# Optimization experiments

Measured on AMD Instinct MI355X. Metric: run time of the kernel, lower is better.

## Reference

```python
"""Hybrid decoder trunk: DEPTH layers, each a single pre-RMSNorm, adaLN-modulated mixer sub-layer with
parallel head groups (Hymba-style): one combined input projection feeds an RWKV-7 time-mixing group
(8 heads x 64, data-dependent decay, vector-valued in-context state update) and a DeepSeek-V3-style
multi-head latent attention group (8 heads, low-rank q / kv latents, decoupled shared rotary key).
Each group output is multiplied by a SiLU gate of the group width (taken from the same projection),
the groups are concatenated and mapped back by one output projection; a final RMSNorm closes the trunk.
Inputs: x (BATCH, SEQ, D_MODEL) f32, c (BATCH, D_MODEL) f32, positions (BATCH, SEQ) int32, weights.
Output: (BATCH, SEQ, D_MODEL).
"""
import jax, jax.numpy as jnp
from jax import lax

D_MODEL = 1024
BATCH = 8
SEQ = 4096
DEPTH = 4

MIX_WIDTH = D_MODEL
RWKV_WIDTH = MIX_WIDTH // 2
RWKV_HEAD = 64
RWKV_HEADS = RWKV_WIDTH // RWKV_HEAD
DECAY_LORA = 64
ICLR_LORA = 64
VMIX_LORA = 32
MLA_WIDTH = MIX_WIDTH - RWKV_WIDTH
MLA_V_HEAD = 64
MLA_HEADS = MLA_WIDTH // MLA_V_HEAD
MLA_NOPE = 64
MLA_ROPE = 32
Q_LORA = 384
KV_LORA = 256
ROPE_THETA = 10000.0
Q_BLOCK = 128
NORM_EPS = 1e-6
GN_EPS = 64e-5

SHIFT_WIDTH = 3 * RWKV_WIDTH + DECAY_LORA + ICLR_LORA
O_GR = SHIFT_WIDTH
O_CQ = O_GR + RWKV_WIDTH
O_CKV = O_CQ + Q_LORA
O_KR = O_CKV + KV_LORA
O_GM = O_KR + MLA_ROPE
IN_WIDTH = O_GM + MLA_WIDTH


def rms_norm(x, g, eps=NORM_EPS):
    xf = x.astype(jnp.float32)
    y = xf * lax.rsqrt(jnp.mean(xf * xf, axis=-1, keepdims=True) + eps)
    return (y * g.astype(jnp.float32)).astype(x.dtype)


def token_shift_lerp(p, mu):
    prev = jnp.pad(p[:, :-1], ((0, 0), (1, 0), (0, 0)))
    return p + (prev - p) * mu


def rope_tables(positions):
    inv = ROPE_THETA ** (-jnp.arange(0, MLA_ROPE, 2, dtype=jnp.float32) / MLA_ROPE)
    ang = positions.astype(jnp.float32)[..., None] * inv
    ang = jnp.concatenate([ang, ang], axis=-1)
    return jnp.cos(ang), jnp.sin(ang)


def apply_rope(x, cos, sin):
    x1, x2 = jnp.split(x, 2, axis=-1)
    rot = jnp.concatenate([-x2, x1], axis=-1)
    return (x.astype(jnp.float32) * cos + rot.astype(jnp.float32) * sin).astype(x.dtype)


def rwkv7_scan(r, w, k, v, kk, a):
    B, S, H, N = r.shape

    def step(state, inp):
        r_t, w_t, k_t, v_t, kk_t, a_t = inp
        sa = jnp.einsum('bhvk,bhk->bhv', state, kk_t)
        state = (state * w_t[:, :, None, :]
                 - sa[..., None] * (kk_t * a_t)[:, :, None, :]
                 + v_t[..., None] * k_t[:, :, None, :])
        y = jnp.einsum('bhvk,bhk->bhv', state, r_t)
        return state, y

    xs = tuple(jnp.moveaxis(t, 1, 0) for t in (r, w, k, v, kk, a))
    s0 = jnp.zeros((B, H, N, N), jnp.float32)
    _, ys = lax.scan(step, s0, xs)
    return jnp.moveaxis(ys, 0, 1)


def group_norm_heads(y, w, b):
    mean = jnp.mean(y, axis=-1, keepdims=True)
    var = jnp.mean(jnp.square(y - mean), axis=-1, keepdims=True)
    yn = (y - mean) * lax.rsqrt(var + GN_EPS)
    return (yn * w.reshape(RWKV_HEADS, RWKV_HEAD).astype(jnp.float32)
            + b.reshape(RWKV_HEADS, RWKV_HEAD).astype(jnp.float32))


def rwkv7_time_mix(p, p_vmix, v_first, mu, mu_v, w0, w_dec_up, a0, w_icl_up, v0, w_vmix_up,
                   k_k, k_a, r_k, lnx_w, lnx_b):
    B, S, _ = p.shape
    H, N = RWKV_HEADS, RWKV_HEAD
    ps = token_shift_lerp(p, mu)
    r, k, v, w_lo, a_lo = jnp.split(
        ps, [RWKV_WIDTH, 2 * RWKV_WIDTH, 3 * RWKV_WIDTH, 3 * RWKV_WIDTH + DECAY_LORA], axis=-1)
    w_log = -jax.nn.softplus(-(w0 + jnp.tanh(w_lo) @ w_dec_up)) - 0.5
    decay = jnp.exp(-jnp.exp(w_log.astype(jnp.float32)))
    a = jax.nn.sigmoid(a0 + a_lo @ w_icl_up)
    if v_first is None:
        v_first = v
    else:
        v_lo = token_shift_lerp(p_vmix, mu_v)
        v = v + (v_first - v) * jax.nn.sigmoid(v0 + v_lo @ w_vmix_up)

    def heads(t):
        return t.reshape(B, S, H, N).astype(jnp.float32)

    kk = heads(k * k_k)
    kk = kk / jnp.maximum(jnp.sqrt(jnp.sum(kk * kk, axis=-1, keepdims=True)), 1e-12)
    k = k * (1 + (a - 1) * k_a)
    rh, kh, vh, ah = heads(r), heads(k), heads(v), heads(a)
    y = rwkv7_scan(rh, heads(decay), kh, vh, kk, ah)
    y = group_norm_heads(y, lnx_w, lnx_b)
    y = y + jnp.sum(rh * kh * r_k.astype(jnp.float32), axis=-1, keepdims=True) * vh
    return y.reshape(B, S, RWKV_WIDTH).astype(p.dtype), v_first


def causal_block_attention(q_nope, q_rope, k_nope, k_rope, v):
    B, S, H, _ = q_nope.shape
    nb = S // Q_BLOCK
    scale = (MLA_NOPE + MLA_ROPE) ** -0.5
    qn = q_nope.reshape(B, nb, Q_BLOCK, H, MLA_NOPE).transpose(1, 0, 2, 3, 4)
    qr = q_rope.reshape(B, nb, Q_BLOCK, H, MLA_ROPE).transpose(1, 0, 2, 3, 4)
    key_idx = jnp.arange(S)

    def block(args):
        qn_b, qr_b, start = args
        s = (jnp.einsum('bqhd,bkhd->bhqk', qn_b, k_nope)
             + jnp.einsum('bqhd,bkd->bhqk', qr_b, k_rope)).astype(jnp.float32) * scale
        q_idx = start + jnp.arange(Q_BLOCK)
        s = jnp.where(key_idx[None, :] <= q_idx[:, None], s, -jnp.inf)
        prob = jax.nn.softmax(s, axis=-1).astype(v.dtype)
        return jnp.einsum('bhqk,bkhd->bqhd', prob, v)

    starts = jnp.arange(nb) * Q_BLOCK
    out = lax.map(block, (qn, qr, starts))
    return out.transpose(1, 0, 2, 3, 4).reshape(B, S, H, MLA_V_HEAD)


def mla_branch(c_q, c_kv, k_rope_in, cos, sin, q_norm_g, kv_norm_g, w_uq, w_ukv):
    B, S, _ = c_q.shape
    H = MLA_HEADS
    q = (rms_norm(c_q, q_norm_g) @ w_uq).reshape(B, S, H, MLA_NOPE + MLA_ROPE)
    q_nope = q[..., :MLA_NOPE]
    q_rope = apply_rope(q[..., MLA_NOPE:], cos[:, :, None, :], sin[:, :, None, :])
    kv = (rms_norm(c_kv, kv_norm_g) @ w_ukv).reshape(B, S, H, MLA_NOPE + MLA_V_HEAD)
    k_nope, v = kv[..., :MLA_NOPE], kv[..., MLA_NOPE:]
    k_rope = apply_rope(k_rope_in, cos, sin)
    y = causal_block_attention(q_nope, q_rope, k_nope, k_rope, v)
    return y.reshape(B, S, MLA_WIDTH)


def setup_inputs(seed: int = 0) -> dict:
    key = jax.random.key(seed)
    ks = iter(jax.random.split(key, 40))
    L, D, Lv = DEPTH, D_MODEL, DEPTH - 1

    def nrm(shape, s):
        return jax.random.normal(next(ks), shape, jnp.float32) * s

    def uni(shape, lo, hi):
        return jax.random.uniform(next(ks), shape, jnp.float32, lo, hi)

    return {
        'x': nrm((BATCH, SEQ, D), 1.0),
        'c': nrm((BATCH, D), 1.0),
        'positions': jnp.broadcast_to(jnp.arange(SEQ, dtype=jnp.int32), (BATCH, SEQ)),
        'norm_g': 1.0 + nrm((L, D), 0.02),
        'w_ada': nrm((L, D, 3 * D), 0.5 * D ** -0.5),
        'b_ada': nrm((L, 3 * D), 0.01),
        'w_in': nrm((L, D, IN_WIDTH), D ** -0.5),
        'w_vmix_down': nrm((Lv, D, VMIX_LORA), D ** -0.5),
        'mu_shift': uni((L, SHIFT_WIDTH), 0.0, 1.0),
        'mu_vmix': uni((Lv, VMIX_LORA), 0.0, 1.0),
        'w0': uni((L, RWKV_WIDTH), -6.5, -1.5),
        'w_decay_up': nrm((L, DECAY_LORA, RWKV_WIDTH), 0.1 * DECAY_LORA ** -0.5),
        'a0': nrm((L, RWKV_WIDTH), 0.1),
        'w_iclr_up': nrm((L, ICLR_LORA, RWKV_WIDTH), 0.3 * ICLR_LORA ** -0.5),
        'v0': 1.0 + nrm((Lv, RWKV_WIDTH), 0.1),
        'w_vmix_up': nrm((Lv, VMIX_LORA, RWKV_WIDTH), 0.3 * VMIX_LORA ** -0.5),
        'k_k': 0.85 + nrm((L, RWKV_WIDTH), 0.02),
        'k_a': 1.0 + nrm((L, RWKV_WIDTH), 0.02),
        'r_k': nrm((L, RWKV_HEADS, RWKV_HEAD), 0.1),
        'lnx_w': 1.0 + nrm((L, RWKV_WIDTH), 0.02),
        'lnx_b': nrm((L, RWKV_WIDTH), 0.01),
        'q_norm_g': 1.0 + nrm((L, Q_LORA), 0.02),
        'kv_norm_g': 1.0 + nrm((L, KV_LORA), 0.02),
        'w_uq': nrm((L, Q_LORA, MLA_HEADS * (MLA_NOPE + MLA_ROPE)), Q_LORA ** -0.5),
        'w_ukv': nrm((L, KV_LORA, MLA_HEADS * (MLA_NOPE + MLA_V_HEAD)), KV_LORA ** -0.5),
        'w_out': nrm((L, MIX_WIDTH, D), MIX_WIDTH ** -0.5),
        'final_g': 1.0 + nrm((D,), 0.02),
    }


def reference(x, c, positions, norm_g, w_ada, b_ada, w_in, w_vmix_down, mu_shift, mu_vmix,
              w0, w_decay_up, a0, w_iclr_up, v0, w_vmix_up, k_k, k_a, r_k, lnx_w, lnx_b,
              q_norm_g, kv_norm_g, w_uq, w_ukv, w_out, final_g):
    cos, sin = rope_tables(positions)
    c_act = jax.nn.silu(c)
    v_first = None
    for l in range(DEPTH):
        mod = c_act @ w_ada[l] + b_ada[l]
        shift, scale, gate = jnp.split(mod, 3, axis=-1)
        h = rms_norm(x, norm_g[l]) * (1 + scale[:, None, :]) + shift[:, None, :]
        if l == 0:
            proj = h @ w_in[0]
            p_vmix, mu_v, v0_l, w_vu = None, None, None, None
        else:
            proj = h @ jnp.concatenate([w_in[l], w_vmix_down[l - 1]], axis=1)
            p_vmix, mu_v, v0_l, w_vu = proj[..., IN_WIDTH:], mu_vmix[l - 1], v0[l - 1], w_vmix_up[l - 1]
        y_rwkv, v_first = rwkv7_time_mix(
            proj[..., :SHIFT_WIDTH], p_vmix, v_first, mu_shift[l], mu_v, w0[l], w_decay_up[l],
            a0[l], w_iclr_up[l], v0_l, w_vu, k_k[l], k_a[l], r_k[l], lnx_w[l], lnx_b[l])
        y_mla = mla_branch(proj[..., O_CQ:O_CKV], proj[..., O_CKV:O_KR], proj[..., O_KR:O_GM],
                           cos, sin, q_norm_g[l], kv_norm_g[l], w_uq[l], w_ukv[l])
        y = jnp.concatenate([y_rwkv * jax.nn.silu(proj[..., O_GR:O_CQ]),
                             y_mla * jax.nn.silu(proj[..., O_GM:IN_WIDTH])], axis=-1)
        x = x + gate[:, None, :] * (y @ w_out[l])
    return rms_norm(x, final_g)
```

## Files before the change

### kernel.hip

```cpp
#include <hip/hip_runtime.h>
#include <hip/hip_cooperative_groups.h>
#include <cstdio>
#include <cstdint>
namespace cg = cooperative_groups;
constexpr int REP_P1 = 1, REP_P2 = 1, REP_P3 = 1, REP_P4 = 1, REP_P5 = 1, REP_P6 = 1, REP_SYNC = 1, REP_P0 = 1;
#define GSYNC() do { for (int r_ = 0; r_ < REP_SYNC; ++r_) xcd_barrier(xb); } while (0)


typedef unsigned short bf16_t;
typedef short bf16x8 __attribute__((ext_vector_type(8)));
typedef float f32x4 __attribute__((ext_vector_type(4)));
typedef float f32x2 __attribute__((ext_vector_type(2)));
typedef unsigned u32x4 __attribute__((ext_vector_type(4)));
typedef unsigned u32x2 __attribute__((ext_vector_type(2)));
#define LAS __attribute__((address_space(3)))

constexpr int DM = 1024, NB = 8, SEQ = 4096, NT = NB * SEQ, TH = NT / 2, NL = 4;
constexpr int NP = 3456;
constexpr int O_GR = 1664, O_CQ = 2176, O_CKV = 2560, O_KR = 2816, O_GM = 2848, INW = 3360;
constexpr float QSCALE = 0.10206207261596577f * 1.4426950408889634f;

constexpr size_t al256(size_t x) { return (x + 255) & ~(size_t)255; }
constexpr size_t OFF_BAR = 0;
constexpr size_t OFF_CTRL = 16384;
// ... 400 lines not shown
                *(u32x4*)(Kh + (size_t)(rbase + tk) * 768 + hh * 96 + c * 8) = *(const u32x4*)(stg + tk * 144 + c * 16);
            }
        } else {
            const int bl = rbase >> 12, s0 = rbase & 4095;
            bf16_t* vb = Vt + ((size_t)(bl * 8 + hh) * 64) * 4096 + s0;
#pragma unroll
            for (int i = 0; i < 8; ++i) {
                const int q = lane + 64 * i, dv = q >> 3, c = q & 7;
                *(u32x4*)(vb + (size_t)dv * 4096 + c * 8) = *(const u32x4*)(stg + dv * 144 + c * 16);
            }
        }
        __syncthreads();
    }
};
struct EpiOut {
    const float* xold; float* xnew; const float* modl; int tgbase; float fac;
    __device__ __forceinline__ void operator()(const f32x4 (&acc)[4][4], int rbase, int cbase, int fr, int fq) const {
#pragma unroll
        for (int mi = 0; mi < 4; ++mi) {
            const int tg = tgbase + rbase + mi * 16 + fr; const float* gp = modl + (size_t)(tg >> 12) * 3072 + 2048;
#pragma unroll
            for (int ni = 0; ni < 4; ++ni) {
                const int col = cbase + ni * 16 + fq * 4;
                const f32x4 xo = *(const f32x4*)(xold + (size_t)tg * 1024 + col), gt = *(const f32x4*)(gp + col);
                *(f32x4*)(xnew + (size_t)tg * 1024 + col) = xo + gt * acc[mi][ni] * fac;
            }
        }
    }
};

struct PrepArgs {
    const bf16_t* proj; const float* mu; const float* muv; const bf16_t* wdec; const bf16_t* wicl; const bf16_t* wvm;
    const float *w0, *a0, *v0, *k_k, *k_a; const float *cs, *sn;
    bf16_t *sr, *sk, *sv, *skk, *skka; float* sw; bf16_t* vfirst; bf16_t* Kh; int layer; int tgbase;
};
__device__ __forceinline__ void lerp8(const bf16_t* cur, const bf16_t* prv, bool hp, const float* mu, float (&o)[8]) {
    const u32x4 c = *(const u32x4*)cur; u32x4 q = (u32x4){0u, 0u, 0u, 0u}; if (hp) q = *(const u32x4*)prv;
    const f32x4 m0 = *(const f32x4*)mu, m1 = *(const f32x4*)(mu + 4);
    const float cv[8] = {bf_lo(c.x), bf_hi(c.x), bf_lo(c.y), bf_hi(c.y), bf_lo(c.z), bf_hi(c.z), bf_lo(c.w), bf_hi(c.w)};
    const float pv[8] = {bf_lo(q.x), bf_hi(q.x), bf_lo(q.y), bf_hi(q.y), bf_lo(q.z), bf_hi(q.z), bf_lo(q.w), bf_hi(q.w)};
    const float mv[8] = {m0.x, m0.y, m0.z, m0.w, m1.x, m1.y, m1.z, m1.w};
#pragma unroll
    for (int j = 0; j < 8; ++j) o[j] = cv[j] + (pv[j] - cv[j]) * mv[j];
}
__device__ __forceinline__ f32x4 lerp4(const bf16_t* cur, const bf16_t* prv, bool hp, const float* mu) {
    const u32x2 c = *(const u32x2*)cur; u32x2 q = (u32x2){0u, 0u}; if (hp) q = *(const u32x2*)prv;
    const f32x4 m = *(const f32x4*)mu;
    const f32x4 cv = (f32x4){bf_lo(c.x), bf_hi(c.x), bf_lo(c.y), bf_hi(c.y)}, pv = (f32x4){bf_lo(q.x), bf_hi(q.x), bf_lo(q.y), bf_hi(q.y)};
    return cv + (pv - cv) * m;
}
__device__ __forceinline__ bf16x8 pack8(const float (&v)[8]) {
    u32x4 w; w.x = pk_bf16(v[0], v[1]); w.y = pk_bf16(v[2], v[3]); w.z = pk_bf16(v[4], v[5]); w.w = pk_bf16(v[6], v[7]);
    return __builtin_bit_cast(bf16x8, w);
}
__device__ __forceinline__ void store4(bf16_t* dst, const f32x4 v) { u32x2 w; w.x = pk_bf16(v.x, v.y); w.y = pk_bf16(v.z, v.w); *(u32x2*)dst = w; }

__device__ __forceinline__ void prep_tile(char* smem, const PrepArgs& a, int tile, int hg) {
    const int tid = otid(), lane = tid & 63, wid = tid >> 6, fr = lane & 15, fq = lane >> 4;
    const int tl = tile * 64 + wid * 16 + fr, tg = a.tgbase + tl;
    char* stg = smem + wid * 15872;
    const int tlw = tile * 64 + wid * 16;
    const bool hp = (tg & 4095) != 0;
    const bf16_t* pr = a.proj + (size_t)tl * NP; const bf16_t* pp = pr - NP;
    if (hg == 0) {
        const u32x2 u1 = *(const u32x2*)(pr + O_KR + fq * 4), u2 = *(const u32x2*)(pr + O_KR + 16 + fq * 4);
        const f32x4 x1 = (f32x4){bf_lo(u1.x), bf_hi(u1.x), bf_lo(u1.y), bf_hi(u1.y)}, x2 = (f32x4){bf_lo(u2.x), bf_hi(u2.x), bf_lo(u2.y), bf_hi(u2.y)};
        const f32x4 cc = *(const f32x4*)(a.cs + (size_t)tg * 16 + fq * 4), sv = *(const f32x4*)(a.sn + (size_t)tg * 16 + fq * 4);
// ... 20 lines not shown
    for (int hh = hg * 2; hh < hg * 2 + 2; ++hh) {
        float ss = 0.f;
#pragma unroll
        for (int nt = 0; nt < 4; ++nt) {
            const int ch = hh * 64 + nt * 16 + fq * 4;
            const f32x4 k4 = lerp4(pr + 512 + ch, pp + 512 + ch, hp, a.mu + 512 + ch);
            const f32x4 kr = k4 * *(const f32x4*)(a.k_k + ch);
            ss += kr.x * kr.x + kr.y * kr.y + kr.z * kr.z + kr.w * kr.w;
        }
        ss += __shfl_xor(ss, 16); ss += __shfl_xor(ss, 32);
        const float inv = 1.0f / fmaxf(sqrtf(ss), 1e-12f);
#pragma unroll
        for (int nt = 0; nt < 4; ++nt) {
            const int cb = hh * 64 + nt * 16, ch = cb + fq * 4;
            f32x4 accw = (f32x4){0.f, 0.f, 0.f, 0.f}, acca = accw, accv = accw;
#pragma unroll
            for (int ks = 0; ks < 2; ++ks) {
                const bf16x8 aw = *(const bf16x8*)(a.wdec + (size_t)(cb + fr) * 64 + ks * 32 + fq * 8);
                const bf16x8 ai = *(const bf16x8*)(a.wicl + (size_t)(cb + fr) * 64 + ks * 32 + fq * 8);
                accw = __builtin_amdgcn_mfma_f32_16x16x32_bf16(aw, bw[ks], accw, 0, 0, 0);
                acca = __builtin_amdgcn_mfma_f32_16x16x32_bf16(ai, ba[ks], acca, 0, 0, 0);
            }
            if (hasv) {
                const bf16x8 avm = *(const bf16x8*)(a.wvm + (size_t)(cb + fr) * 32 + fq * 8);
                accv = __builtin_amdgcn_mfma_f32_16x16x32_bf16(avm, bv, accv, 0, 0, 0);
            }
            const f32x4 r4 = lerp4(pr + ch, pp + ch, hp, a.mu + ch);
            const f32x4 k4 = lerp4(pr + 512 + ch, pp + 512 + ch, hp, a.mu + 512 + ch);
            f32x4 v4 = lerp4(pr + 1024 + ch, pp + 1024 + ch, hp, a.mu + 1024 + ch);
            const f32x4 w0v = *(const f32x4*)(a.w0 + ch), a0v = *(const f32x4*)(a.a0 + ch), kkv = *(const f32x4*)(a.k_k + ch), kav = *(const f32x4*)(a.k_a + ch);
            f32x4 dec, aa;
#pragma unroll
            for (int j = 0; j < 4; ++j) {
                dec[j] = __expf(-0.6065306597126334f * sigmoidf_(w0v[j] + accw[j]));
                aa[j] = sigmoidf_(a0v[j] + acca[j]);
            }
            if (hasv) {
                const f32x4 v0v = *(const f32x4*)(a.v0 + ch);
                const u32x2 uf = *(const u32x2*)(a.vfirst + (size_t)tg * 512 + ch);
                const f32x4 vf = (f32x4){bf_lo(uf.x), bf_hi(uf.x), bf_lo(uf.y), bf_hi(uf.y)};
#pragma unroll
                for (int j = 0; j < 4; ++j) v4[j] = v4[j] + (vf[j] - v4[j]) * sigmoidf_(v0v[j] + accv[j]);
            } else {
                store4(a.vfirst + (size_t)tg * 512 + ch, v4);
            }
            const f32x4 kk = k4 * kkv * inv;
            const f32x4 kp = k4 * ((aa - 1.0f) * kav + 1.0f);
            {
                const int so = fr * 144 + nt * 32 + fq * 8;
                store4((bf16_t*)(stg + so), r4); store4((bf16_t*)(stg + 2304 + so), kp); store4((bf16_t*)(stg + 4608 + so), v4);
                store4((bf16_t*)(stg + 6912 + so), kk); store4((bf16_t*)(stg + 9216 + so), kk * aa);
                *(f32x4*)(stg + 11520 + fr * 272 + nt * 64 + fq * 16) = dec;
            }
        }
        {
#pragma unroll
            for (int i = 0; i < 2; ++i) {
                const int q = lane + 64 * i, tk = q >> 3, c = q & 7;
                const size_t go = (size_t)(tlw + tk) * 512 + hh * 64 + c * 8; const int lo = tk * 144 + c * 16;
                *(u32x4*)(a.sr + go) = *(const u32x4*)(stg + lo); *(u32x4*)(a.sk + go) = *(const u32x4*)(stg + 2304 + lo); *(u32x4*)(a.sv + go) = *(const u32x4*)(stg + 4608 + lo);
                *(u32x4*)(a.skk + go) = *(const u32x4*)(stg + 6912 + lo); *(u32x4*)(a.skka + go) = *(const u32x4*)(stg + 9216 + lo);
            }
#pragma unroll
            for (int i = 0; i < 4; ++i) {
                const int q = lane + 64 * i, tk = q >> 4, c = q & 15;
                *(u32x4*)(a.sw + (size_t)(tlw + tk) * 512 + hh * 64 + c * 4) = *(const u32x4*)(stg + 11520 + tk * 272 + c * 16);
            }
        }
    }
    __syncthreads();
}

struct ScanArgs { const bf16_t *sr, *sk, *sv, *skk, *skka; const float* sw; float* yraw; float* zbuf; float* sfin; };
__device__ __forceinline__ void cvt_store8(float* dst, const u32x4 u) {
    *(f32x4*)dst = (f32x4){bf_lo(u.x), bf_hi(u.x), bf_lo(u.y), bf_hi(u.y)};
    *(f32x4*)(dst + 4) = (f32x4){bf_lo(u.z), bf_hi(u.z), bf_lo(u.w), bf_hi(u.w)};
}
__device__ __forceinline__ void scan_tile(char* smem, const ScanArgs& a, int mode, int bl, int hh, int g) {
    const int tid = otid(), lane = tid & 63, wid = tid >> 6, rl = lane >> 4, c = lane & 15;
    float* L = (float*)smem;
    float* ybuf = L + 2 * 5376;
    const size_t tokbase = (size_t)bl * 4096 + (mode ? 2048 : 0);
    const int colh = hh * 64, i0 = g * 16;
    const bf16_t* src0 = (tid < 128) ? a.skk : a.skka;
    const bf16_t* src1 = (tid < 128) ? a.sk : a.sr;
    const int rem = tid & 127, tokA = rem >> 3, chA = rem & 7;
    const size_t gofsA = (size_t)tokA * 512 + colh + chA * 8;
    const int ldsA0 = (1 + (tid >> 7)) * 1024 + tokA * 64 + chA * 8, ldsA1 = (3 + (tid >> 7)) * 1024 + tokA * 64 + chA * 8;
    const size_t gofsW = (size_t)(tid >> 4) * 512 + colh + (tid & 15) * 4;
    const int ldsW = (tid >> 4) * 64 + (tid & 15) * 4;
    const size_t gofsV = (size_t)((tid & 31) >> 1) * 512 + colh + i0 + (tid & 1) * 8;
    const int ldsV = 5120 + ((tid & 31) >> 1) * 16 + (tid & 1) * 8;
    const bool ldv = tid < 32 && mode != 2;
    f32x2 S01 = (f32x2){0.f, 0.f}, S23 = (f32x2){0.f, 0.f};
    if (mode == 2) { const int d = (i0 + wid * 4 + rl) - c * 4; S01.x = d == 0 ? 1.f : 0.f; S01.y = d == 1 ? 1.f : 0.f; S23.x = d == 2 ? 1.f : 0.f; S23.y = d == 3 ? 1.f : 0.f; }
    u32x4 qa, qb, qv = (u32x4){0u, 0u, 0u, 0u}; f32x4 qw;
    {
        const size_t tb = tokbase * 512;
        qa = *(const u32x4*)(src0 + tb + gofsA); qb = *(const u32x4*)(src1 + tb + gofsA); qw = *(const f32x4*)(a.sw + tb + gofsW);
// ... 152 lines not shown
            for (int dvt = 0; dvt < 4; ++dvt)
#pragma unroll
                for (int kb = 0; kb < 2; ++kb)
#pragma unroll
                    for (int qi = 0; qi < 2; ++qi) o[dvt][qi] = __builtin_amdgcn_mfma_f32_16x16x32_bf16(vfr[dvt][kb], pf[kb][qi], o[dvt][qi], 0, 0, 0);
        }
    };
#pragma unroll 1
    for (int j = 0; j < nkv; j += 2) {
        if (j + 2 < nkv) ATT_LOAD(rkB, rvB, j + 2);
        compute(j, smem);
        ATT_WRITE(rkA, rvA, 1);
        __syncthreads();
        if (j + 3 < nkv) ATT_LOAD(rkA, rvA, j + 3);
        compute(j + 1, smem + 23552);
        if (j + 2 < nkv) ATT_WRITE(rkB, rvB, 0);
        __syncthreads();
    }
#undef ATT_LOAD
#undef ATT_WRITE
#pragma unroll
    for (int qi = 0; qi < 2; ++qi) {
        float lt = lsum[qi]; lt += __shfl_xor(lt, 16); lt += __shfl_xor(lt, 32);
        const float inv = 1.0f / lt;
        const int tl = tok0 + qw0 + qi * 16 + fr;
#pragma unroll
        for (int dvt = 0; dvt < 4; ++dvt) {
            const int dv = dvt * 16 + fq * 4;
            const u32x2 gu = *(const u32x2*)(proj + (size_t)tl * NP + O_GM + hh * 64 + dv);
            const f32x4 gg = (f32x4){bf_lo(gu.x), bf_hi(gu.x), bf_lo(gu.y), bf_hi(gu.y)};
            f32x4 r;
#pragma unroll
            for (int jj = 0; jj < 4; ++jj) r[jj] = o[dvt][qi][jj] * inv * siluf_(gg[jj]);
            store4((bf16_t*)(smem + wid * 4608 + (qi * 16 + fr) * 144 + dv * 2), r);
        }
    }
#pragma unroll
    for (int i = 0; i < 4; ++i) {
        const int q = lane + 64 * i, row = q >> 3, c = q & 7;
        *(u32x4*)(ycat + (size_t)(tok0 + qw0 + row) * 1024 + 512 + hh * 64 + c * 8) = *(const u32x4*)(smem + wid * 4608 + row * 144 + c * 16);
    }
}

struct FinArgs { const float* yraw; const bf16_t *sr, *sk, *sv; const bf16_t* proj; const float *lnw, *lnb, *rk; bf16_t* ycat; const float* zbuf; const float* sfin; };
__device__ void rwkv_finalize(const FinArgs& a) {
    const int tid_ = otid(); const int lane = tid_ & 63, gw = blockIdx.x * 4 + (tid_ >> 6), nw = gridDim.x * 4;
    for (int u = gw; u < TH * 2; u += nw) {
        const int tl = u >> 1, ch = ((u & 1) * 4 + (lane >> 4)) * 64 + (lane & 15) * 4;
        f32x4 y = *(const f32x4*)(a.yraw + (size_t)tl * 512 + ch);
        const float mean = dpp_sum16(y.x + y.y + y.z + y.w) * (1.0f / 64.0f);
        const f32x4 d = y - mean;
        const float var = dpp_sum16(d.x * d.x + d.y * d.y + d.z * d.z + d.w * d.w) * (1.0f / 64.0f);
        const float rstd = rsqrtf(var + 64e-5f);
        const u32x2 ur = *(const u32x2*)(a.sr + (size_t)tl * 512 + ch), uk = *(const u32x2*)(a.sk + (size_t)tl * 512 + ch), uv = *(const u32x2*)(a.sv + (size_t)tl * 512 + ch);
        const f32x4 r4 = (f32x4){bf_lo(ur.x), bf_hi(ur.x), bf_lo(ur.y), bf_hi(ur.y)}, k4 = (f32x4){bf_lo(uk.x), bf_hi(uk.x), bf_lo(uk.y), bf_hi(uk.y)};
        const f32x4 v4 = (f32x4){bf_lo(uv.x), bf_hi(uv.x), bf_lo(uv.y), bf_hi(uv.y)};
        const f32x4 rkv = *(const f32x4*)(a.rk + ch), lw = *(const f32x4*)(a.lnw + ch), lb = *(const f32x4*)(a.lnb + ch);
        const f32x4 t = r4 * k4 * rkv;
        const float bon = dpp_sum16(t.x + t.y + t.z + t.w);
        const u32x2 gu = *(const u32x2*)(a.proj + (size_t)tl * NP + O_GR + ch);
        const f32x4 gg = (f32x4){bf_lo(gu.x), bf_hi(gu.x), bf_lo(gu.y), bf_hi(gu.y)};
        f32x4 o = d * rstd * lw + lb + v4 * bon;
#pragma unroll
        for (int j = 0; j < 4; ++j) o[j] *= siluf_(gg[j]);
        store4(a.ycat + (size_t)tl * 1024 + ch, o);
    }
}


struct CopArgs { const bf16_t *sr, *sk, *sv, *skk, *skka; const float* sw; char* cops; };
__device__ __forceinline__ float mm16(const float* A, float sa, float ia, const float* B, float sb, float ib, int t, int j) {
    float acc = 0.f;
#pragma unroll
    for (int i = 0; i < 16; ++i) { const float av = sa * A[t * 17 + i] + (i == t ? ia : 0.f); const float bv = sb * B[i * 17 + j] + (i == j ? ib : 0.f); acc += av * bv; }
    return acc;
}
__device__ __forceinline__ float mm16p(const float* A, const float* B, int t, int j) {
    float acc = 0.f;
#pragma unroll
    for (int q = 0; q < 4; ++q) {
        const f32x4 a4 = *(const f32x4*)(A + t * 20 + q * 4);
        acc += a4.x * B[(q * 4 + 0) * 20 + j] + a4.y * B[(q * 4 + 1) * 20 + j] + a4.z * B[(q * 4 + 2) * 20 + j] + a4.w * B[(q * 4 + 3) * 20 + j];
    }
    return acc;
}
__device__ __forceinline__ f32x4 unpk4(const u32x2 u) { return (f32x4){bf_lo(u.x), bf_hi(u.x), bf_lo(u.y), bf_hi(u.y)}; }
__device__ __forceinline__ bf16_t bf1(float x) { return (bf16_t)(pk_bf16(x, 0.f) & 0xffffu); }
struct CopIn { f32x4 w4; u32x2 ukk, uka, uk, ur, uv; };
__device__ __forceinline__ void cop_in_load(CopIn& r, const CopArgs& a, int unit, int t, int cq) {
    const int c = unit & 255, bh = unit >> 8;
    const size_t gofs = ((size_t)(bh >> 3) * 4096 + c * 16 + t) * 512 + (bh & 7) * 64 + cq * 4;
    r.w4 = *(const f32x4*)(a.sw + gofs);
    r.ukk = *(const u32x2*)(a.skk + gofs); r.uka = *(const u32x2*)(a.skka + gofs); r.uk = *(const u32x2*)(a.sk + gofs); r.ur = *(const u32x2*)(a.sr + gofs); r.uv = *(const u32x2*)(a.sv + gofs);
}
__device__ void cop_phase(char* smem, const CopArgs& a) {
    const int tid = otid(), t = tid >> 4, cq = tid & 15, j = cq;
    float* F = (float*)smem;
    float* Wc = F; float* KAP = F + 1088; float* RT = F + 2176; float* KT = F + 3264; float* BT = F + 4352;
    float* SM = F + 5440;
    bf16_t* STG = (bf16_t*)(F + 5440 + 15 * 320);
#define SMAT(i) (SM + (i) * 320)
    int unit = blockIdx.x;
    if (unit >= 8192) return;
    CopIn cur, nxt;
    cop_in_load(cur, a, unit, t, cq);
    nxt = cur;
#pragma unroll 1
    for (; unit < 8192; unit += gridDim.x) {
        if (unit + (int)gridDim.x < 8192) cop_in_load(nxt, a, unit + gridDim.x, t, cq);
        __syncthreads();
        *(f32x4*)(Wc + t * 68 + cq * 4) = cur.w4;
        __syncthreads();
        if (tid < 64) {
            float x[16];
#pragma unroll
            for (int i = 0; i < 16; ++i) x[i] = Wc[i * 68 + tid];
#pragma unroll
            for (int i = 1; i < 16; ++i) x[i] *= x[i - 1];
#pragma unroll
            for (int i = 0; i < 16; ++i) Wc[i * 68 + tid] = x[i];
        }
        __syncthreads();
        const f32x4 Wt = *(const f32x4*)(Wc + t * 68 + cq * 4);
        f32x4 Wp = (f32x4){1.f, 1.f, 1.f, 1.f}; if (t > 0) Wp = *(const f32x4*)(Wc + (t - 1) * 68 + cq * 4);
        const f32x4 WC = *(const f32x4*)(Wc + 15 * 68 + cq * 4);
        {
            const f32x4 rW = (f32x4){1.0f / Wt.x, 1.0f / Wt.y, 1.0f / Wt.z, 1.0f / Wt.w};
            *(f32x4*)(KAP + t * 68 + cq * 4) = unpk4(cur.ukk) * Wp;
            *(f32x4*)(RT + t * 68 + cq * 4) = unpk4(cur.ur) * Wt;
            *(f32x4*)(KT + t * 68 + cq * 4) = unpk4(cur.uk) * rW;
            *(f32x4*)(BT + t * 68 + cq * 4) = unpk4(cur.uka) * rW;
        }
        __syncthreads();
        {
            float m1 = 0.f, m2 = 0.f, m3 = 0.f, m4 = 0.f;
#pragma unroll 4
            for (int i = 0; i < 16; ++i) {
                const f32x4 ka = *(const f32x4*)(KAP + t * 68 + i * 4), rt = *(const f32x4*)(RT + t * 68 + i * 4), kt = *(const f32x4*)(KT + j * 68 + i * 4), bt = *(const f32x4*)(BT + j * 68 + i * 4);
                m1 += ka.x * kt.x + ka.y * kt.y + ka.z * kt.z + ka.w * kt.w; m2 += ka.x * bt.x + ka.y * bt.y + ka.z * bt.z + ka.w * bt.w;
                m3 += rt.x * kt.x + rt.y * kt.y + rt.z * kt.z + rt.w * kt.w; m4 += rt.x * bt.x + rt.y * bt.y + rt.z * bt.z + rt.w * bt.w;
            }
            const float idv = t == j ? 1.f : 0.f;
            SMAT(0)[t * 20 + j] = j < t ? m1 : 0.f; SMAT(1)[t * 20 + j] = j < t ? m2 : 0.f; SMAT(2)[t * 20 + j] = j <= t ? m3 : 0.f; SMAT(3)[t * 20 + j] = j <= t ? m4 : 0.f;
            SMAT(12)[t * 20 + j] = idv - (j < t ? m2 : 0.f);
        }
        __syncthreads();
        const float idv = t == j ? 1.f : 0.f;
        { const float v = mm16p(SMAT(1), SMAT(1), t, j); SMAT(4)[t * 20 + j] = v; SMAT(13)[t * 20 + j] = v + idv; } __syncthreads();
        { const float v = mm16p(SMAT(4), SMAT(4), t, j); SMAT(5)[t * 20 + j] = v; SMAT(14)[t * 20 + j] = v + idv;
          SMAT(7)[t * 20 + j] = mm16p(SMAT(12), SMAT(13), t, j); } __syncthreads();
        SMAT(6)[t * 20 + j] = mm16p(SMAT(5), SMAT(5), t, j) + idv;
        SMAT(8)[t * 20 + j] = mm16p(SMAT(7), SMAT(14), t, j); __syncthreads();
        SMAT(9)[t * 20 + j] = mm16p(SMAT(8), SMAT(6), t, j); __syncthreads();
        SMAT(10)[t * 20 + j] = mm16p(SMAT(9), SMAT(0), t, j);
        SMAT(11)[t * 20 + j] = mm16p(SMAT(3), SMAT(9), t, j); __syncthreads();
        char* U = a.cops + (size_t)unit * COP_STRIDE;
        ((bf16_t*)(U + 4096))[t * 16 + j] = bf1(SMAT(2)[t * 20 + j] - mm16p(SMAT(11), SMAT(0), t, j));
        f32x4 q3 = (f32x4){0.f, 0.f, 0.f, 0.f}, q1 = *(const f32x4*)(RT + t * 68 + cq * 4), kh = *(const f32x4*)(KT + t * 68 + cq * 4);
#pragma unroll 4
        for (int i = 0; i < 16; ++i) {
            const f32x4 kap = *(const f32x4*)(KAP + i * 68 + cq * 4), bt = *(const f32x4*)(BT + i * 68 + cq * 4);
            q3 += kap * SMAT(9)[t * 20 + i]; q1 -= kap * SMAT(11)[t * 20 + i]; kh -= bt * SMAT(10)[i * 20 + t];
        }
        kh = kh * WC;
        const f32x4 bhv = *(const f32x4*)(BT + t * 68 + cq * 4) * WC;
        const int p0 = 32 * (cq >> 3) + 8 * (cq & 3) + 4 * ((cq >> 2) & 1);
        store4((bf16_t*)U + t * 64 + p0, q3);
        store4((bf16_t*)U + (16 + t) * 64 + p0, q1);
        const int so = (t >> 2) * 8 + (t & 3);
#pragma unroll
        for (int jj = 0; jj < 4; ++jj) { STG[(cq * 4 + jj) * 32 + so] = bf1(bhv[jj]); STG[(cq * 4 + jj) * 32 + so + 4] = bf1(kh[jj]); }
        STG[2048 + (cq * 4 + 0) * 16 + t] = (bf16_t)(cur.uv.x & 0xffffu); STG[2048 + (cq * 4 + 1) * 16 + t] = (bf16_t)(cur.uv.x >> 16);
        STG[2048 + (cq * 4 + 2) * 16 + t] = (bf16_t)(cur.uv.y & 0xffffu); STG[2048 + (cq * 4 + 3) * 16 + t] = (bf16_t)(cur.uv.y >> 16);
        if (tid < 64) ((float*)(U + 10752))[tid] = Wc[15 * 68 + tid];
        __syncthreads();
        *(u32x4*)(U + 4608 + tid * 16) = *(const u32x4*)((const char*)STG + tid * 16);
        if (tid < 128) *(u32x4*)(U + 8704 + tid * 16) = *(const u32x4*)((const char*)STG + 4096 + tid * 16);
        cur = nxt;
    }
#undef SMAT
}

__device__ __forceinline__ int cop_lds_of(int q) {
    if (q < 256) { const int row = q >> 3, pos = q & 7; return row * 128 + ((pos ^ ((row >> 1) & 7)) << 4); }
    if (q < 288) return q * 16;
    if (q < 544) { const int q2 = q - 288; return 4608 + (q2 & 3) * 1024 + (q2 >> 2) * 16; }
    return q * 16;
}
struct CopOps { u32x4 qc[2][2]; u32x2 q2; u32x4 bk[4]; u32x2 vt; f32x4 wc[4]; };
__device__ void chunk_scan(char* smem, const char* cops, float* yraw, int bl, int hh) {
    const int tid = otid(), lane = tid & 63, w = tid >> 6, fr = lane & 15, fq = lane >> 4;
    f32x4 st[4];
#pragma unroll
    for (int kt = 0; kt < 4; ++kt) st[kt] = (f32x4){0.f, 0.f, 0.f, 0.f};
    const char* U = cops + (size_t)((bl * 8 + hh) * 256) * COP_STRIDE + tid * 16;
    float* yp = yraw + ((size_t)bl * 4096 + fq * 4) * 512 + hh * 64 + w * 16 + fr;
    const int l0 = cop_lds_of(tid), l1 = cop_lds_of(tid + 256), l2 = cop_lds_of(tid < 176 ? tid + 512 : 0);
    const bool has2 = tid < 176;
    const int qo0 = fr * 128 + (((0 * 4 + fq) ^ ((fr >> 1) & 7)) << 4), qo1 = fr * 128 + (((1 * 4 + fq) ^ ((fr >> 1) & 7)) << 4);
    const int q2o = 4096 + fr * 32 + fq * 8, bko = 4608 + fq * 1024 + fr * 16, vto = 8704 + (w * 16 + fr) * 32 + fq * 8, wco = 10752 + fq * 16;
    u32x4 sA[3], sB[3], sC[3], sD[3];
    __builtin_amdgcn_s_setprio(3);
#define CS_LOAD(S, C) do { const char* g_ = U + (size_t)(C) * COP_STRIDE; S[0] = *(const u32x4*)g_; S[1] = *(const u32x4*)(g_ + 4096); if (has2) S[2] = *(const u32x4*)(g_ + 8192); } while (0)
#define CS_WRITE(S, SLOT) do { char* d_ = smem + (SLOT) * 11008; *(u32x4*)(d_ + l0) = S[0]; *(u32x4*)(d_ + l1) = S[1]; if (has2) *(u32x4*)(d_ + l2) = S[2]; } while (0)
    sA[2] = (u32x4){0u, 0u, 0u, 0u}; sB[2] = sA[2]; sC[2] = sA[2]; sD[2] = sA[2];
    CS_LOAD(sA, 0); CS_LOAD(sB, 1); CS_LOAD(sC, 2); CS_LOAD(sD, 3);
    CopOps R0, R1;
// ... 33 lines not shown
            acc = __builtin_amdgcn_mfma_f32_16x16x32_bf16(__builtin_bit_cast(bf16x8, bk[kt]), __builtin_bit_cast(bf16x8, xh), acc, 0, 0, 0);
            acc = __builtin_amdgcn_mfma_f32_16x16x32_bf16(__builtin_bit_cast(bf16x8, bk[kt]), __builtin_bit_cast(bf16x8, xl), acc, 0, 0, 0);
            st[kt] = acc;
        }
    };
    CS_WRITE(sA, 0); CS_LOAD(sA, 4);
    __syncthreads();
    ldsload(R0, smem);
#define CS_STEP(S, C, RC, RN) do { if ((C) + 1 < 256) CS_WRITE(S, ((C) + 1) & 1); if ((C) + 5 < 256) CS_LOAD(S, (C) + 5); __syncthreads(); \
        if ((C) + 1 < 256) ldsload(RN, smem + (((C) + 1) & 1) * 11008); compute((C), RC); } while (0)
#pragma unroll 1
    for (int c = 0; c < 256; c += 4) { CS_STEP(sB, c, R0, R1); CS_STEP(sC, c + 1, R1, R0); CS_STEP(sD, c + 2, R0, R1); CS_STEP(sA, c + 3, R1, R0); }
#undef CS_STEP
#undef CS_LOAD
#undef CS_WRITE
    __builtin_amdgcn_s_setprio(0);
    __syncthreads();
}

__global__ void __launch_bounds__(256, 2) fwd_megakernel(Params p) {
    __shared__ __attribute__((aligned(16))) char smem[65536 + 64];
    cg::grid_group grid = cg::this_grid();
    if (threadIdx.x == 0) { ((volatile LAS unsigned*)(smem + 65536))[0] = 0u; ((volatile LAS unsigned*)(smem + 65536))[1] = 0u; }
    __syncthreads();
    const XcdBarrier xb = xcd_barrier_post((unsigned*)(p.ws + OFF_BAR), (volatile LAS unsigned*)(smem + 65536));
    const unsigned cu_key = (xb.x & 7u) * 256u + ((unsigned)__builtin_amdgcn_s_getreg((7 << 11) | (8 << 6) | 4) & 0xffu);
    if (threadIdx.x == 0) (void)xb_add((unsigned*)(p.ws + OFF_CUCNT) + cu_key, 1u);
    char* ws = p.ws;
    float* mod = (float*)(ws + OFF_MOD);
    const float* cs = (const float*)(ws + OFF_COS); const float* sn = (const float*)(ws + OFF_SIN);
    bf16_t* hbuf = (bf16_t*)(ws + OFF_H);
    bf16_t* proj = (bf16_t*)(ws + OFF_PROJ);
    bf16_t *sr = (bf16_t*)(ws + OFF_SR), *sk = (bf16_t*)(ws + OFF_SK), *sv = (bf16_t*)(ws + OFF_SV), *skk = (bf16_t*)(ws + OFF_SKK), *skka = (bf16_t*)(ws + OFF_SKKA);
    float* sw = (float*)(ws + OFF_SW);
    float *rsq = (float*)(ws + OFF_RSQ), *rskv = (float*)(ws + OFF_RSKV);
    bf16_t *Qh = (bf16_t*)(ws + OFF_Q), *Kh = (bf16_t*)(ws + OFF_K), *Vt = (bf16_t*)(ws + OFF_VT);
    float* yraw = (float*)(ws + OFF_YRAW);
    bf16_t* ycat = (bf16_t*)(ws + OFF_YCAT);
    bf16_t* vfirst = (bf16_t*)(ws + OFF_VFIRST);
    int* ctrl = (int*)(ws + OFF_CTRL);
    volatile int* s_item = (volatile int*)(smem + 65536 + 16);

    for (int rep = 0; rep < REP_P0; ++rep) prologue(smem, p);
    grid.sync();
    bool scan_role;
    {
        const unsigned k2 = (cu_key & ~255u) + threadIdx.x;
        const int lidx = __syncthreads_count(k2 < cu_key && xb_ld((unsigned*)(p.ws + OFF_CUCNT) + k2) > 0u);
        scan_role = lidx < 24;
    }

    norm_phase(p.x, p.norm_g, mod, hbuf, 0);
    GSYNC();
#pragma unroll 1
    for (int l = 0; l < NL; ++l) {
        const float* modl = mod + (size_t)l * 8 * 3072;
#pragma unroll 1
        for (int half = 0; half < 2; ++half) {
            const int tgbase = half * TH;
            {
                EpiProj e{proj, rsq, rskv, smem};
                const bf16_t* A = hbuf; const bf16_t* Bt = (const bf16_t*)(ws + OFF_WIN) + (size_t)l * NP * 1024;
                const int xcd = blockIdx.x & 7, loc = blockIdx.x >> 3, nloc = gridDim.x >> 3;
                for (int rep = 0; rep < REP_P2; ++rep) {
                if (rep) xcd_barrier(xb);
                for (int jn = loc; jn < 432; jn += nloc) {
                    const int mg = jn / 216, rem = jn - mg * 216, nt = rem >> 3, mi = rem & 7, mt = xcd * 16 + mg * 8 + mi;
                    gemm_tile(smem, A, 1024, Bt, 1024, 1024, mt * 128, nt * 128, e);
                }
                }
            }
            GSYNC();
            {
                PrepArgs pa;
                pa.proj = proj; pa.mu = p.mu_shift + l * 1664; pa.muv = p.mu_vmix + (l > 0 ? (l - 1) * 32 : 0);
                pa.wdec = (const bf16_t*)(ws + OFF_WDEC) + (size_t)l * 512 * 64; pa.wicl = (const bf16_t*)(ws + OFF_WICL) + (size_t)l * 512 * 64;
                pa.wvm = (const bf16_t*)(ws + OFF_WVM) + (size_t)l * 512 * 32;
                pa.w0 = p.w0 + l * 512; pa.a0 = p.a0 + l * 512; pa.v0 = p.v0 + (l > 0 ? (l - 1) * 512 : 0); pa.k_k = p.k_k + l * 512; pa.k_a = p.k_a + l * 512;
                pa.cs = cs; pa.sn = sn; pa.sr = sr; pa.sk = sk; pa.sv = sv; pa.skk = skk; pa.skka = skka; pa.sw = sw; pa.vfirst = vfirst; pa.Kh = Kh;
                pa.layer = l; pa.tgbase = tgbase;
                EpiKV ekv{Kh, Vt, rskv, smem};
                EpiQ eq{Qh, rsq, cs, sn, tgbase, smem};
                const bf16_t* Bkv = (const bf16_t*)(ws + OFF_WUKV) + (size_t)l * 1024 * 256; const bf16_t* Bq = (const bf16_t*)(ws + OFF_WUQ) + (size_t)l * 768 * 384;
                for (int rep = 0; rep < REP_P3; ++rep) {
                if (rep) xcd_barrier(xb);
                {
                    for (int it = blockIdx.x; it < 1024; it += gridDim.x) prep_tile(smem, pa, it >> 2, it & 3);
                    const int xcd = blockIdx.x & 7, loc = blockIdx.x >> 3, nloc = gridDim.x >> 3;
                    for (int j = loc; j < 128; j += nloc) gemm_tile(smem, proj + O_CKV, NP, Bkv, 256, 256, (xcd * 16 + (j >> 3)) * 128, (j & 7) * 128, ekv);
                    for (int j = loc; j < 96; j += nloc) { const int ml = j / 6, nt = j - ml * 6; gemm_tile(smem, proj + O_CQ, NP, Bq, 384, 384, (xcd * 16 + ml) * 128, nt * 128, eq); }
                }
                }
            }
            GSYNC();
            {
                CopArgs ca{sr, sk, sv, skk, skka, sw, ws + OFF_COPS};
                cop_phase(smem, ca);
            }
            GSYNC();
            {
                int* ctr = ctrl + (l * 2 + half);
                for (;;) {
                    __syncthreads();
                    if (threadIdx.x == 0) *s_item = atomicAdd(ctr, 1);
                    __syncthreads();
                    const int item = *s_item;
                    const int nconv = (half == 0 && l + 1 < NL) ? 512 : 0;
                    if (item >= 32 + 1024 + nconv) break;
                    if (item < 32) chunk_scan(smem, ws + OFF_COPS, yraw, item >> 3, item & 7);
                    else if (item < 32 + 1024) { const int t = item - 32, qt = 31 - (t >> 5), bh = t & 31; attn_tile(smem, Qh, Kh, Vt, proj, ycat, bh >> 3, bh & 7, qt); }
                    else convert_layer(smem, p, l + 1, item - (32 + 1024), 512);
                }
            }
            GSYNC();
            {
                FinArgs fa{yraw, sr, sk, sv, proj, p.lnx_w + l * 512, p.lnx_b + l * 512, p.r_k + l * 512, ycat, nullptr, nullptr};
                for (int rep = 0; rep < REP_P5; ++rep) { if (rep) xcd_barrier(xb); rwkv_finalize(fa); }
                const int ln = half == 0 ? l : l + 1, hn = half ^ 1;
                if (ln < NL) norm_phase(ln == 0 ? p.x : p.out, p.norm_g + ln * 1024, mod + (size_t)ln * 8 * 3072, hbuf, hn * TH);
            }
            GSYNC();
            {
                for (int rep = 0; rep < REP_P6; ++rep) {
                if (rep) xcd_barrier(xb);
                EpiOut eo{l == 0 ? p.x : p.out, p.out, modl, tgbase, rep == REP_P6 - 1 ? 1.0f : 0.0f};
                const bf16_t* Bo = (const bf16_t*)(ws + OFF_WOUT) + (size_t)l * 1024 * 1024;
                {
                    const int xcd = blockIdx.x & 7, loc = blockIdx.x >> 3, nloc = gridDim.x >> 3;
                    for (int j = loc; j < 128; j += nloc) gemm_tile(smem, ycat, 1024, Bo, 1024, 1024, (xcd * 16 + (j >> 3)) * 128, (j & 7) * 128, eo);
// ... 36 lines not shown
```

Baseline: 6.487 ms.

## Store log-decay in bf16 and prefix-sum it in the chunk ops phase

The prep phase now writes the negative log-decay exponent (the scaled sigmoid) as bf16 instead of the f32 decay value. The chunk phase builds cumulative products as a prefix sum of exponents and recovers decay and inverse decay with exp, which avoids the reciprocal and may be better conditioned. This halves the decay buffer traffic, but the exponents now carry bf16 precision. Separately, the MLA attention epilogue writes gated outputs straight to global memory and drops the LDS staging and coalesced copy-out, which may lower write coalescing.

```diff
diff --git a/kernel.hip b/kernel.hip
--- a/kernel.hip
+++ b/kernel.hip
@@ -456,7 +456,7 @@
 struct PrepArgs {
     const bf16_t* proj; const float* mu; const float* muv; const bf16_t* wdec; const bf16_t* wicl; const bf16_t* wvm;
     const float *w0, *a0, *v0, *k_k, *k_a; const float *cs, *sn;
-    bf16_t *sr, *sk, *sv, *skk, *skka; float* sw; bf16_t* vfirst; bf16_t* Kh; int layer; int tgbase;
+    bf16_t *sr, *sk, *sv, *skk, *skka; bf16_t* se; bf16_t* vfirst; bf16_t* Kh; int layer; int tgbase;
 };
 __device__ __forceinline__ void lerp8(const bf16_t* cur, const bf16_t* prv, bool hp, const float* mu, float (&o)[8]) {
     const u32x4 c = *(const u32x4*)cur; u32x4 q = (u32x4){0u, 0u, 0u, 0u}; if (hp) q = *(const u32x4*)prv;
@@ -543,7 +543,7 @@
             f32x4 dec, aa;
 #pragma unroll
             for (int j = 0; j < 4; ++j) {
-                dec[j] = __expf(-0.6065306597126334f * sigmoidf_(w0v[j] + accw[j]));
+                dec[j] = 0.6065306597126334f * sigmoidf_(w0v[j] + accw[j]);
                 aa[j] = sigmoidf_(a0v[j] + acca[j]);
             }
             if (hasv) {
@@ -561,7 +561,7 @@
                 const int so = fr * 144 + nt * 32 + fq * 8;
                 store4((bf16_t*)(stg + so), r4); store4((bf16_t*)(stg + 2304 + so), kp); store4((bf16_t*)(stg + 4608 + so), v4);
                 store4((bf16_t*)(stg + 6912 + so), kk); store4((bf16_t*)(stg + 9216 + so), kk * aa);
-                *(f32x4*)(stg + 11520 + fr * 272 + nt * 64 + fq * 16) = dec;
+                store4((bf16_t*)(stg + 11520 + so), dec);
             }
         }
         {
@@ -571,11 +571,7 @@
                 const size_t go = (size_t)(tlw + tk) * 512 + hh * 64 + c * 8; const int lo = tk * 144 + c * 16;
                 *(u32x4*)(a.sr + go) = *(const u32x4*)(stg + lo); *(u32x4*)(a.sk + go) = *(const u32x4*)(stg + 2304 + lo); *(u32x4*)(a.sv + go) = *(const u32x4*)(stg + 4608 + lo);
                 *(u32x4*)(a.skk + go) = *(const u32x4*)(stg + 6912 + lo); *(u32x4*)(a.skka + go) = *(const u32x4*)(stg + 9216 + lo);
-            }
-#pragma unroll
-            for (int i = 0; i < 4; ++i) {
-                const int q = lane + 64 * i, tk = q >> 4, c = q & 15;
-                *(u32x4*)(a.sw + (size_t)(tlw + tk) * 512 + hh * 64 + c * 4) = *(const u32x4*)(stg + 11520 + tk * 272 + c * 16);
+                *(u32x4*)(a.se + go) = *(const u32x4*)(stg + 11520 + lo);
             }
         }
     }
@@ -794,13 +790,8 @@
             f32x4 r;
 #pragma unroll
             for (int jj = 0; jj < 4; ++jj) r[jj] = o[dvt][qi][jj] * inv * siluf_(gg[jj]);
-            store4((bf16_t*)(smem + wid * 4608 + (qi * 16 + fr) * 144 + dv * 2), r);
-        }
-    }
-#pragma unroll
-    for (int i = 0; i < 4; ++i) {
-        const int q = lane + 64 * i, row = q >> 3, c = q & 7;
-        *(u32x4*)(ycat + (size_t)(tok0 + qw0 + row) * 1024 + 512 + hh * 64 + c * 8) = *(const u32x4*)(smem + wid * 4608 + row * 144 + c * 16);
+            store4(ycat + (size_t)tl * 1024 + 512 + hh * 64 + dv, r);
+        }
     }
 }
 
@@ -830,7 +821,7 @@
 }
 
 
-struct CopArgs { const bf16_t *sr, *sk, *sv, *skk, *skka; const float* sw; char* cops; };
+struct CopArgs { const bf16_t *sr, *sk, *sv, *skk, *skka; const bf16_t* se; char* cops; };
 __device__ __forceinline__ float mm16(const float* A, float sa, float ia, const float* B, float sb, float ib, int t, int j) {
     float acc = 0.f;
 #pragma unroll
@@ -848,11 +839,11 @@
 }
 __device__ __forceinline__ f32x4 unpk4(const u32x2 u) { return (f32x4){bf_lo(u.x), bf_hi(u.x), bf_lo(u.y), bf_hi(u.y)}; }
 __device__ __forceinline__ bf16_t bf1(float x) { return (bf16_t)(pk_bf16(x, 0.f) & 0xffffu); }
-struct CopIn { f32x4 w4; u32x2 ukk, uka, uk, ur, uv; };
+struct CopIn { u32x2 ue, ukk, uka, uk, ur, uv; };
 __device__ __forceinline__ void cop_in_load(CopIn& r, const CopArgs& a, int unit, int t, int cq) {
     const int c = unit & 255, bh = unit >> 8;
     const size_t gofs = ((size_t)(bh >> 3) * 4096 + c * 16 + t) * 512 + (bh & 7) * 64 + cq * 4;
-    r.w4 = *(const f32x4*)(a.sw + gofs);
+    r.ue = *(const u32x2*)(a.se + gofs);
     r.ukk = *(const u32x2*)(a.skk + gofs); r.uka = *(const u32x2*)(a.skka + gofs); r.uk = *(const u32x2*)(a.sk + gofs); r.ur = *(const u32x2*)(a.sr + gofs); r.uv = *(const u32x2*)(a.sv + gofs);
 }
 __device__ void cop_phase(char* smem, const CopArgs& a) {
@@ -871,23 +862,24 @@
     for (; unit < 8192; unit += gridDim.x) {
         if (unit + (int)gridDim.x < 8192) cop_in_load(nxt, a, unit + gridDim.x, t, cq);
         __syncthreads();
-        *(f32x4*)(Wc + t * 68 + cq * 4) = cur.w4;
+        *(f32x4*)(Wc + t * 68 + cq * 4) = unpk4(cur.ue);
         __syncthreads();
         if (tid < 64) {
             float x[16];
 #pragma unroll
             for (int i = 0; i < 16; ++i) x[i] = Wc[i * 68 + tid];
 #pragma unroll
-            for (int i = 1; i < 16; ++i) x[i] *= x[i - 1];
+            for (int i = 1; i < 16; ++i) x[i] += x[i - 1];
 #pragma unroll
             for (int i = 0; i < 16; ++i) Wc[i * 68 + tid] = x[i];
         }
         __syncthreads();
-        const f32x4 Wt = *(const f32x4*)(Wc + t * 68 + cq * 4);
-        f32x4 Wp = (f32x4){1.f, 1.f, 1.f, 1.f}; if (t > 0) Wp = *(const f32x4*)(Wc + (t - 1) * 68 + cq * 4);
-        const f32x4 WC = *(const f32x4*)(Wc + 15 * 68 + cq * 4);
+        const f32x4 ct = *(const f32x4*)(Wc + t * 68 + cq * 4), cC = *(const f32x4*)(Wc + 15 * 68 + cq * 4);
+        f32x4 cp = (f32x4){0.f, 0.f, 0.f, 0.f}; if (t > 0) cp = *(const f32x4*)(Wc + (t - 1) * 68 + cq * 4);
+        const f32x4 Wt = (f32x4){__expf(-ct.x), __expf(-ct.y), __expf(-ct.z), __expf(-ct.w)}, Wp = (f32x4){__expf(-cp.x), __expf(-cp.y), __expf(-cp.z), __expf(-cp.w)};
+        const f32x4 WC = (f32x4){__expf(-cC.x), __expf(-cC.y), __expf(-cC.z), __expf(-cC.w)};
         {
-            const f32x4 rW = (f32x4){1.0f / Wt.x, 1.0f / Wt.y, 1.0f / Wt.z, 1.0f / Wt.w};
+            const f32x4 rW = (f32x4){__expf(ct.x), __expf(ct.y), __expf(ct.z), __expf(ct.w)};
             *(f32x4*)(KAP + t * 68 + cq * 4) = unpk4(cur.ukk) * Wp;
             *(f32x4*)(RT + t * 68 + cq * 4) = unpk4(cur.ur) * Wt;
             *(f32x4*)(KT + t * 68 + cq * 4) = unpk4(cur.uk) * rW;
@@ -934,7 +926,7 @@
         for (int jj = 0; jj < 4; ++jj) { STG[(cq * 4 + jj) * 32 + so] = bf1(bhv[jj]); STG[(cq * 4 + jj) * 32 + so + 4] = bf1(kh[jj]); }
         STG[2048 + (cq * 4 + 0) * 16 + t] = (bf16_t)(cur.uv.x & 0xffffu); STG[2048 + (cq * 4 + 1) * 16 + t] = (bf16_t)(cur.uv.x >> 16);
         STG[2048 + (cq * 4 + 2) * 16 + t] = (bf16_t)(cur.uv.y & 0xffffu); STG[2048 + (cq * 4 + 3) * 16 + t] = (bf16_t)(cur.uv.y >> 16);
-        if (tid < 64) ((float*)(U + 10752))[tid] = Wc[15 * 68 + tid];
+        if (tid < 64) ((float*)(U + 10752))[tid] = __expf(-Wc[15 * 68 + tid]);
         __syncthreads();
         *(u32x4*)(U + 4608 + tid * 16) = *(const u32x4*)((const char*)STG + tid * 16);
         if (tid < 128) *(u32x4*)(U + 8704 + tid * 16) = *(const u32x4*)((const char*)STG + 4096 + tid * 16);
@@ -1034,7 +1026,7 @@
     bf16_t* hbuf = (bf16_t*)(ws + OFF_H);
     bf16_t* proj = (bf16_t*)(ws + OFF_PROJ);
     bf16_t *sr = (bf16_t*)(ws + OFF_SR), *sk = (bf16_t*)(ws + OFF_SK), *sv = (bf16_t*)(ws + OFF_SV), *skk = (bf16_t*)(ws + OFF_SKK), *skka = (bf16_t*)(ws + OFF_SKKA);
-    float* sw = (float*)(ws + OFF_SW);
+    bf16_t* se = (bf16_t*)(ws + OFF_SW);
     float *rsq = (float*)(ws + OFF_RSQ), *rskv = (float*)(ws + OFF_RSKV);
     bf16_t *Qh = (bf16_t*)(ws + OFF_Q), *Kh = (bf16_t*)(ws + OFF_K), *Vt = (bf16_t*)(ws + OFF_VT);
     float* yraw = (float*)(ws + OFF_YRAW);
@@ -1079,7 +1071,7 @@
                 pa.wdec = (const bf16_t*)(ws + OFF_WDEC) + (size_t)l * 512 * 64; pa.wicl = (const bf16_t*)(ws + OFF_WICL) + (size_t)l * 512 * 64;
                 pa.wvm = (const bf16_t*)(ws + OFF_WVM) + (size_t)l * 512 * 32;
                 pa.w0 = p.w0 + l * 512; pa.a0 = p.a0 + l * 512; pa.v0 = p.v0 + (l > 0 ? (l - 1) * 512 : 0); pa.k_k = p.k_k + l * 512; pa.k_a = p.k_a + l * 512;
-                pa.cs = cs; pa.sn = sn; pa.sr = sr; pa.sk = sk; pa.sv = sv; pa.skk = skk; pa.skka = skka; pa.sw = sw; pa.vfirst = vfirst; pa.Kh = Kh;
+                pa.cs = cs; pa.sn = sn; pa.sr = sr; pa.sk = sk; pa.sv = sv; pa.skk = skk; pa.skka = skka; pa.se = se; pa.vfirst = vfirst; pa.Kh = Kh;
                 pa.layer = l; pa.tgbase = tgbase;
                 EpiKV ekv{Kh, Vt, rskv, smem};
                 EpiQ eq{Qh, rsq, cs, sn, tgbase, smem};
@@ -1096,7 +1088,7 @@
             }
             GSYNC();
             {
-                CopArgs ca{sr, sk, sv, skk, skka, sw, ws + OFF_COPS};
+                CopArgs ca{sr, sk, sv, skk, skka, se, ws + OFF_COPS};
                 cop_phase(smem, ca);
             }
             GSYNC();
```

Result: no change. 6.384 ms (-1.6%).
